# Kernel tuning notes

Hardware: AMD Instinct MI355X
Metric: run time of the kernel (lower is better)

Reference implementation:

```python
import jax, jax.numpy as jnp
from jax import lax
import numpy as np

D_MODEL = 1024
BATCH = 8
SEQ = 8192
DEPTH = 2

GRID_W = 64
CTX_LEN = 256
N_BRANCH = 3
GLA_HEADS = 4
GLA_DK = 64
GLA_DV = 128
GLA_GATE_RANK = 16
GLA_GATE_NORM = 16.0
GLA_CHUNK = 64
MLA_HEADS = 8
MLA_Q_LORA = 256
MLA_KV_LORA = 128
MLA_NOPE = 64
MLA_ROPE = 32
MLA_DV = 64
ROPE_THETA = 10000.0
ROPE_FREQS = MLA_ROPE // 4
Q_BLOCK = 128
SC_W = 512
D_FF = 2816
NORM_EPS = 1e-6
IN_SIZES = (GLA_HEADS * GLA_DK, GLA_HEADS * GLA_DK, GLA_HEADS * GLA_DV, GLA_HEADS * GLA_DV,
            2 * GLA_GATE_RANK, MLA_Q_LORA, MLA_KV_LORA, MLA_ROPE, SC_W, SC_W, SC_W,
            N_BRANCH * D_MODEL)
IN_W = sum(IN_SIZES)


def rms_norm(x, g):
    xf = x.astype(jnp.float32)
    y = xf * lax.rsqrt(jnp.mean(xf * xf, axis=-1, keepdims=True) + NORM_EPS)
    return (y * g).astype(x.dtype)


def modulate(h, shift, scale):
    return h * (1.0 + scale) + shift


def flip(t):
    return jnp.flip(t, axis=1)


def split_proj(p):
    idx = np.cumsum(IN_SIZES)[:-1].tolist()
    return jnp.split(p, idx, axis=-1)


def dwconv3(u, w):
    L = u.shape[1]
    up = jnp.pad(u, ((0, 0), (1, 1), (0, 0)))
    return up[:, 0:L] * w[0] + up[:, 1:L + 1] * w[1] + up[:, 2:L + 2] * w[2]


def axial_rope(rows):
    row = jnp.repeat(jnp.arange(rows, dtype=jnp.float32), GRID_W)
    col = jnp.tile(jnp.arange(GRID_W, dtype=jnp.float32), rows)
    inv = ROPE_THETA ** (-jnp.arange(ROPE_FREQS, dtype=jnp.float32) / ROPE_FREQS)
    ang = jnp.stack([row[:, None] * inv, col[:, None] * inv], axis=1)
    return jnp.cos(ang), jnp.sin(ang)


def apply_rope(x, cos, sin):
    xr = x.reshape(x.shape[:-1] + (2, 2, ROPE_FREQS)).astype(jnp.float32)
    x0, x1 = xr[..., 0, :], xr[..., 1, :]
    out = jnp.stack([x0 * cos - x1 * sin, x1 * cos + x0 * sin], axis=-2)
    return out.reshape(x.shape).astype(x.dtype)


def gla_heads(t, dh):
    return t.reshape(t.shape[0], t.shape[1], GLA_HEADS, dh)


def gla_log_decay(lr, w2, b2):
    z = (lr @ w2 + b2).astype(jnp.float32)
    return gla_heads(jax.nn.log_sigmoid(z) / GLA_GATE_NORM, GLA_DK)


def gla_chunked(q, k, v, log_a, s0):
    B, L, H, DK = q.shape
    DV = v.shape[-1]
    nc = L // GLA_CHUNK
    to_chunks = lambda t: t.reshape(B, nc, GLA_CHUNK, H, t.shape[-1])
    qc, kc, vc = to_chunks(q), to_chunks(k), to_chunks(v)
    b = jnp.cumsum(to_chunks(log_a).astype(jnp.float32), axis=2)
    b_last = b[:, :, -1:]
    q_in = qc * jnp.exp(b)
    k_in = kc * jnp.exp(-b)
    k_st = kc * jnp.exp(b_last - b)
    lower = jnp.tril(jnp.ones((GLA_CHUNK, GLA_CHUNK), dtype=bool))
    a_intra = jnp.where(lower, jnp.einsum('bnihd,bnjhd->bnhij', q_in, k_in), 0.0)
    o_intra = jnp.einsum('bnhij,bnjhv->bnihv', a_intra, vc)
    u = jnp.einsum('bnjhd,bnjhv->bnhdv', k_st, vc)
    decay = jnp.exp(b_last[:, :, 0])

    def step(s, xs):
        q_n, d_n, u_n = xs
        o_n = jnp.einsum('bihd,bhdv->bihv', q_n, s)
        return d_n[..., None] * s + u_n, o_n

    s_fin, o_inter = lax.scan(step, s0.astype(jnp.float32),
                              (q_in.swapaxes(0, 1), decay.swapaxes(0, 1), u.swapaxes(0, 1)))
    o = o_intra + o_inter.swapaxes(0, 1)
    return o.reshape(B, L, H, DV).astype(v.dtype), s_fin


def gla_final_state(k, v, log_a):
    b = jnp.cumsum(log_a.astype(jnp.float32), axis=1)
    return jnp.einsum('blhd,blhv->bhdv', k * jnp.exp(b[:, -1:] - b), v)


def gla_branch(q_a, k_a, v_a, r_a, alr, lp, s_f0, s_b0):
    B, L = q_a.shape[:2]
    q = gla_heads(q_a, GLA_DK) * GLA_DK ** -0.5
    k = gla_heads(k_a, GLA_DK)
    v = gla_heads(v_a, GLA_DV)
    lr_f, lr_b = jnp.split(alr, 2, axis=-1)
    la_f = gla_log_decay(lr_f, lp['w_gk2'][0], lp['b_gk2'][0])
    la_b = gla_log_decay(lr_b, lp['w_gk2'][1], lp['b_gk2'][1])
    o_f, _ = gla_chunked(q, k, v, la_f, s_f0)
    o_b, _ = gla_chunked(flip(q), flip(k), flip(v), flip(la_b), s_b0)
    o = rms_norm(o_f + flip(o_b), lp['gla_norm_g'].reshape(GLA_HEADS, GLA_DV))
    return (o.reshape(B, L, GLA_HEADS * GLA_DV) * jax.nn.silu(r_a)) @ lp['w_br_a']


def mla_q(cq, lp, rope):
    B, L = cq.shape[:2]
    q = (rms_norm(cq, lp['mla_q_norm_g']) @ lp['w_uq']).reshape(B, L, MLA_HEADS, MLA_NOPE + MLA_ROPE)
    if rope is not None:
        q_rope = apply_rope(q[..., MLA_NOPE:], rope[0][:, None], rope[1][:, None])
        q = jnp.concatenate([q[..., :MLA_NOPE], q_rope], axis=-1)
    return q * (MLA_NOPE + MLA_ROPE) ** -0.5


def mla_kv(ckv, kr, lp, rope):
    B, L = ckv.shape[:2]
    kv = (rms_norm(ckv, lp['mla_kv_norm_g']) @ lp['w_ukv']).reshape(B, L, MLA_HEADS, MLA_NOPE + MLA_DV)
    k_nope, v = kv[..., :MLA_NOPE], kv[..., MLA_NOPE:]
    if rope is not None:
        kr = apply_rope(kr, rope[0], rope[1])
    k_rope = jnp.broadcast_to(kr[:, :, None, :], (B, L, MLA_HEADS, MLA_ROPE))
    return jnp.concatenate([k_nope, k_rope], axis=-1), v


def softmax_attend(q, k, v):
    s = jnp.einsum('bqhd,bkhd->bhqk', q, k).astype(jnp.float32)
    p = jax.nn.softmax(s, axis=-1).astype(v.dtype)
    return jnp.einsum('bhqk,bkhv->bqhv', p, v)


def blocked_attend(q, k, v):
    B, L, H, Dq = q.shape
    qb = q.reshape(B, L // Q_BLOCK, Q_BLOCK, H, Dq).swapaxes(0, 1)
    o = lax.map(lambda qq: softmax_attend(qq, k, v), qb)
    return o.swapaxes(0, 1).reshape(B, L, H, v.shape[-1])


def short_conv_branch(sb, sc, sx, lp):
    return (sb * dwconv3(sc * sx, lp['sc_w'])) @ lp['w_br_c']


def merge_branches(y_a, y_b, y_c, gates, lp):
    g_a, g_b, g_c = jnp.split(jax.nn.sigmoid(gates), N_BRANCH, axis=-1)
    return (g_a * y_a + g_b * y_b + g_c * y_c) @ lp['w_o']


def context_memory(proj_c, lp):
    _, k_a, v_a, _, alr, _, ckv, kr, _, _, _, _ = split_proj(proj_c)
    k = gla_heads(k_a, GLA_DK)
    v = gla_heads(v_a, GLA_DV)
    lr_f, lr_b = jnp.split(alr, 2, axis=-1)
    s_f = gla_final_state(k, v, gla_log_decay(lr_f, lp['w_gk2'][0], lp['b_gk2'][0]))
    s_b = gla_final_state(flip(k), flip(v), flip(gla_log_decay(lr_b, lp['w_gk2'][1], lp['b_gk2'][1])))
    k_m, v_m = mla_kv(ckv, kr, lp, None)
    return (k_m, v_m, s_f, s_b)


def latent_mixers(proj, lp, rope, mem):
    k_ctx, v_ctx, s_f, s_b = mem
    q_a, k_a, v_a, r_a, alr, cq, ckv, kr, sb, sc, sx, gates = split_proj(proj)
    y_a = gla_branch(q_a, k_a, v_a, r_a, alr, lp, s_f, s_b)
    q = mla_q(cq, lp, rope)
    k, v = mla_kv(ckv, kr, lp, rope)
    o = blocked_attend(q, jnp.concatenate([k, k_ctx], axis=1), jnp.concatenate([v, v_ctx], axis=1))
    y_b = o.reshape(o.shape[0], o.shape[1], MLA_HEADS * MLA_DV) @ lp['w_br_b']
    y_c = short_conv_branch(sb, sc, sx, lp)
    return merge_branches(y_a, y_b, y_c, gates, lp)


def context_mixers(proj_c, lp, mem):
    k_ctx, v_ctx, _, _ = mem
    q_a, k_a, v_a, r_a, alr, cq, _, _, sb, sc, sx, gates = split_proj(proj_c)
    zero = jnp.zeros((proj_c.shape[0], GLA_HEADS, GLA_DK, GLA_DV), jnp.float32)
    y_a = gla_branch(q_a, k_a, v_a, r_a, alr, lp, zero, zero)
    o = softmax_attend(mla_q(cq, lp, None), k_ctx, v_ctx)
    y_b = o.reshape(o.shape[0], o.shape[1], MLA_HEADS * MLA_DV) @ lp['w_br_b']
    y_c = short_conv_branch(sb, sc, sx, lp)
    return merge_branches(y_a, y_b, y_c, gates, lp)


def conv_ffn(h, lp):
    g = dwconv3(h @ lp['w_ffn_gate'], lp['ffn_conv_w']) + lp['ffn_conv_b']
    return (jax.nn.silu(g) * (h @ lp['w_ffn_up'])) @ lp['w_ffn_down']


def setup_inputs(seed: int = 0) -> dict:
    key = jax.random.key(seed)
    ks = iter(jax.random.split(key, 32))

    def nrm(shape, scale):
        return jax.random.normal(next(ks), shape, jnp.float32) * scale

    def gain(shape):
        return 1.0 + nrm(shape, 0.05)

    L = DEPTH
    D = D_MODEL
    return {
        'x': nrm((BATCH, SEQ, D), 1.0),
        'c': nrm((BATCH, D), 1.0),
        'ctx': nrm((BATCH, CTX_LEN, D), 1.0),
        'c_ctx': nrm((D,), 1.0),
        'w_ada': nrm((L, D, 6 * D), 0.5 * D ** -0.5),
        'b_ada': nrm((L, 6 * D), 0.02),
        'norm1_g': gain((L, D)),
        'w_in': nrm((L, D, IN_W), D ** -0.5),
        'w_gk2': nrm((L, 2, GLA_GATE_RANK, GLA_HEADS * GLA_DK), GLA_GATE_RANK ** -0.5),
        'b_gk2': nrm((L, 2, GLA_HEADS * GLA_DK), 0.1),
        'gla_norm_g': gain((L, GLA_HEADS * GLA_DV)),
        'mla_q_norm_g': gain((L, MLA_Q_LORA)),
        'w_uq': nrm((L, MLA_Q_LORA, MLA_HEADS * (MLA_NOPE + MLA_ROPE)), MLA_Q_LORA ** -0.5),
        'mla_kv_norm_g': gain((L, MLA_KV_LORA)),
        'w_ukv': nrm((L, MLA_KV_LORA, MLA_HEADS * (MLA_NOPE + MLA_DV)), MLA_KV_LORA ** -0.5),
        'sc_w': nrm((L, 3, SC_W), 3 ** -0.5),
        'w_br_a': nrm((L, GLA_HEADS * GLA_DV, D), (GLA_HEADS * GLA_DV) ** -0.5),
        'w_br_b': nrm((L, MLA_HEADS * MLA_DV, D), (MLA_HEADS * MLA_DV) ** -0.5),
        'w_br_c': nrm((L, SC_W, D), SC_W ** -0.5),
        'w_o': nrm((L, D, D), D ** -0.5),
        'norm2_g': gain((L, D)),
        'w_ffn_gate': nrm((L, D, D_FF), D ** -0.5),
        'w_ffn_up': nrm((L, D, D_FF), D ** -0.5),
        'ffn_conv_w': nrm((L, 3, D_FF), 3 ** -0.5),
        'ffn_conv_b': nrm((L, D_FF), 0.02),
        'w_ffn_down': nrm((L, D_FF, D), D_FF ** -0.5),
        'final_norm_g': gain((D,)),
    }


def reference(x, c, ctx, c_ctx, w_ada, b_ada, norm1_g, w_in, w_gk2, b_gk2, gla_norm_g,
              mla_q_norm_g, w_uq, mla_kv_norm_g, w_ukv, sc_w, w_br_a, w_br_b, w_br_c, w_o,
              norm2_g, w_ffn_gate, w_ffn_up, ffn_conv_w, ffn_conv_b, w_ffn_down, final_norm_g):
    rows = x.shape[1] // GRID_W
    rope = axial_rope(rows)
    xc = ctx
    for l in range(DEPTH):
        last = l == DEPTH - 1
        lp = {
            'w_gk2': w_gk2[l], 'b_gk2': b_gk2[l], 'gla_norm_g': gla_norm_g[l],
            'mla_q_norm_g': mla_q_norm_g[l], 'w_uq': w_uq[l],
            'mla_kv_norm_g': mla_kv_norm_g[l], 'w_ukv': w_ukv[l], 'sc_w': sc_w[l],
            'w_br_a': w_br_a[l], 'w_br_b': w_br_b[l], 'w_br_c': w_br_c[l], 'w_o': w_o[l],
            'w_ffn_gate': w_ffn_gate[l], 'w_ffn_up': w_ffn_up[l], 'ffn_conv_w': ffn_conv_w[l],
            'ffn_conv_b': ffn_conv_b[l], 'w_ffn_down': w_ffn_down[l],
        }
        mod = jax.nn.silu(c) @ w_ada[l] + b_ada[l]
        mod_c = jax.nn.silu(c_ctx) @ w_ada[l] + b_ada[l]
        sh1, sc1, g1, sh2, sc2, g2 = jnp.split(mod[:, None, :], 6, axis=-1)
# ... rest of the reference not shown
```

## Files before the change

kernel.hip:

```cpp
#include <hip/hip_runtime.h>
#include <hip/hip_cooperative_groups.h>
#include <cstdio>
#include <cstdint>
namespace cg = cooperative_groups;

typedef unsigned short u16;
typedef __attribute__((ext_vector_type(8))) short bf16x8;
typedef __attribute__((ext_vector_type(4))) float f32x4;
typedef __attribute__((ext_vector_type(16))) float f32x16;

#ifndef SINGLE_LAUNCH
#define SINGLE_LAUNCH 1
#endif

constexpr int DM = 1024, SEQ = 8192, CTXL = 256, NBATCH = 8, INW = 6592, INWP = 6656, DFF = 2816;
constexpr int C_QA = 0, C_KA = 256, C_VA = 512, C_RA = 1024, C_ALR = 1536, C_CQ = 1568, C_CKV = 1824,
              C_KR = 1952, C_SB = 1984, C_SC = 2496, C_SX = 3008, C_GATE = 3520;
constexpr int NKEY = SEQ + CTXL;
constexpr int NCHUNK = NKEY / 64;
constexpr float EPS = 1e-6f;
constexpr int LDS_BYTES = 65536 + 256;
constexpr int SLOT_OFF = 65536;
constexpr int NPH_PER = 11;
constexpr int NBG = 4;
// ... 77 lines not shown
__device__ __forceinline__ float sigmoid_f(float x) { return 1.f / (1.f + __expf(-x)); }

__device__ __forceinline__ void rowinfo(int r, int NB, int& bl, int& pos, int& isctx) {
  const int nl = NB * SEQ;
  if (r < nl) { bl = r >> 13; pos = r & (SEQ - 1); isctx = 0; }
  else { const int rc = r - nl; bl = rc >> 8; pos = rc & (CTXL - 1); isctx = 1; }
}
__device__ __forceinline__ int chunk_row(int bl, int cidx, int NB) {
  return cidx < 128 ? bl * SEQ + cidx * 64 : NB * SEQ + bl * CTXL + (cidx - 128) * 64;
}

template <class CntF, class BodyF>
__device__ __forceinline__ void run_q8(int* ctr8, CntF cntf, BodyF body) {
  volatile int* slot = (volatile int*)(smem + SLOT_OFF);
  int q = blockIdx.x & 7, tries = 0, item;
  __syncthreads();
  if (threadIdx.x == 0) {
    int v = atomicAdd(&ctr8[q], 1);
    while (v >= cntf(q) && tries < 8) { q = (q + 1) & 7; ++tries; if (tries < 8) v = atomicAdd(&ctr8[q], 1); }
    slot[0] = (tries < 8) ? v : -1; slot[1] = q; slot[2] = tries;
  }
  __syncthreads();
  item = slot[0]; q = slot[1]; tries = slot[2];
  while (item >= 0) {
    int nxt = 0;
    if (threadIdx.x == 0) nxt = atomicAdd(&ctr8[q], 1);
    body(q, item);
    __syncthreads();
    if (threadIdx.x == 0) {
      int qq = q, t = tries;
      while (nxt >= cntf(qq) && t < 8) { qq = (qq + 1) & 7; ++t; if (t < 8) nxt = atomicAdd(&ctr8[qq], 1); }
      slot[0] = (t < 8) ? nxt : -1; slot[1] = qq; slot[2] = t;
    }
    __syncthreads();
    item = slot[0]; q = slot[1]; tries = slot[2];
  }
}
#define QA_CNT(N) [=](int q_) { return ((N) - q_ + 7) >> 3; }
#define QA_ID(q_, j_) ((j_) * 8 + (q_))

__device__ __forceinline__ int opaque_tid() {
  int t = threadIdx.x;
  asm volatile("" : "+v"(t));
  return t;
}
#define TIDX opaque_tid()
__device__ __forceinline__ float wave_sum(float v) {
  v += __shfl_xor(v, 32); v += __shfl_xor(v, 16); v += __shfl_xor(v, 8);
  v += __shfl_xor(v, 4); v += __shfl_xor(v, 2); v += __shfl_xor(v, 1);
  return v;
}

__device__ __forceinline__ int lds_byte(int r, int c) {
  const int st = (r >> 4) * 2 + (c >> 5), rr = r & 15, cc = c & 31, ob = rr * 64 + cc * 2;
  return st * 1024 + (ob ^ (((ob >> 9) & 1) << 5));
}
__device__ __forceinline__ void stage_rc(int b, int& R, int& C) {
  const int st = b >> 10, sb = b & 1023, swz = sb ^ (((sb >> 9) & 1) << 5);
  R = (st >> 1) * 16 + (swz >> 6); C = (st & 1) * 32 + ((swz & 63) >> 1);
}

__device__ __forceinline__ void glds16(const void* g, void* l) {
  __builtin_amdgcn_global_load_lds((const __attribute__((address_space(1))) unsigned*)g,
                                   (__attribute__((address_space(3))) unsigned*)l, 16, 0, 0);
}

template <int NWI>
__device__ __forceinline__ void gemm_core(const u16* __restrict__ X, int ldx, const u16* __restrict__ W, int ldw,
                                          int K, f32x4 (&acc)[NWI][4]) {
  const int tid = TIDX, lane = tid & 63, wid = tid >> 6;
  const int wr = wid >> 1, wc = wid & 1, fr = lane & 15, fq = lane >> 4;
#pragma unroll
  for (int a = 0; a < NWI; ++a)
#pragma unroll
    for (int b = 0; b < 4; ++b) acc[a][b] = f32x4{0.f, 0.f, 0.f, 0.f};
  const int srow = tid >> 3, schunk = (tid & 7) ^ ((tid >> 4) & 7);
  const u16* xg = X + (size_t)srow * ldx + schunk * 8;
  const u16* wg = W + (size_t)srow * ldw + schunk * 8;
  const int xs = 32 * ldx, ws_ = 32 * ldw;
  const int g = fr >> 1;
  const int lo0 = fr * 128 + ((fq ^ g) << 4), lo1 = fr * 128 + (((fq ^ g) ^ 4) << 4);
  const char* xb = smem + wr * 8192;
  const char* wb = smem + 16384 + wc * (NWI * 2048);
  char* sdst = smem + tid * 16;
  const int nt = K >> 6;
  __syncthreads();
#pragma unroll
  for (int i = 0; i < 4; ++i) {
    glds16(xg + i * xs, sdst + i * 4096);
    if (i < NWI) glds16(wg + i * ws_, sdst + 16384 + i * 4096);
  }
  for (int kt = 0; kt < nt; ++kt) {
    asm volatile("s_waitcnt vmcnt(0)" ::: "memory");
    __syncthreads();
    const int cb = (kt & 1) * 32768;
    if (kt + 1 < nt) {
      const int nb = 32768 - cb;
      const int ko = (kt + 1) * 64;
#pragma unroll
      for (int i = 0; i < 4; ++i) {
        glds16(xg + i * xs + ko, sdst + nb + i * 4096);
        if (i < NWI) glds16(wg + i * ws_ + ko, sdst + nb + 16384 + i * 4096);
      }
    }
    bf16x8 wf[2][NWI], xf[2][4];
#pragma unroll
    for (int i = 0; i < NWI; ++i) {
      wf[0][i] = *(const bf16x8*)(wb + cb + i * 2048 + lo0);
      wf[1][i] = *(const bf16x8*)(wb + cb + i * 2048 + lo1);
    }
#pragma unroll
    for (int i = 0; i < 4; ++i) {
      xf[0][i] = *(const bf16x8*)(xb + cb + i * 2048 + lo0);
      xf[1][i] = *(const bf16x8*)(xb + cb + i * 2048 + lo1);
    }
    __builtin_amdgcn_sched_barrier(0);
#pragma unroll
    for (int k = 0; k < 2; ++k)
#pragma unroll
      for (int wi = 0; wi < NWI; ++wi)
#pragma unroll
        for (int xi = 0; xi < 4; ++xi)
          acc[wi][xi] = __builtin_amdgcn_mfma_f32_16x16x32_bf16(wf[k][wi], xf[k][xi], acc[wi][xi], 0, 0, 0);
    __builtin_amdgcn_sched_barrier(0);
  }
}

#define EPI_VARS const int tid_ = TIDX, lane_ = tid_ & 63, wid_ = tid_ >> 6; \
  const int wr_ = wid_ >> 1, wc_ = wid_ & 1, fr_ = lane_ & 15, fq_ = lane_ >> 4; (void)fq_; (void)fr_; (void)wr_; (void)wc_;
#define EPI_TR(xi) (wr_ * 64 + (xi) * 16 + fr_)
#define EPI_NN(wi) (wc_ * 64 + (wi) * 16 + fq_ * 4)

template <int NWI>
__device__ __forceinline__ void store_tile_bf16(const uint2 (&o)[NWI][4], u16* dst_wave, size_t ld) {
  constexpr int RB = NWI * 32, CPR = RB / 16;
  const int tid = TIDX, lane = tid & 63, wid = tid >> 6, fr = lane & 15, fq = lane >> 4;
  char* lb = smem + wid * 8192;
#pragma unroll
  for (int wi = 0; wi < NWI; ++wi)
#pragma unroll
    for (int xi = 0; xi < 4; ++xi) {
      const int r = xi * 16 + fr, c = wi * 2 + (fq >> 1);
      *(uint2*)(lb + r * RB + ((c ^ (r & (CPR - 1))) << 4) + (fq & 1) * 8) = o[wi][xi];
    }
#pragma unroll
  for (int it = 0; it < CPR; ++it) {
    const int idx = it * 64 + lane, row = idx / CPR, c = idx % CPR;
    const uint4 v = *(const uint4*)(lb + row * RB + ((c ^ (row & (CPR - 1))) << 4));
    *(uint4*)(dst_wave + (size_t)row * ld + c * 8) = v;
  }
}

__device__ __forceinline__ void tile_order(int t, int MT, int NT, int& mt, int& nt) {
  constexpr int GM = 8;
  const int band = t / (GM * NT), rem = t - band * GM * NT;
  const int m0 = band * GM;
  const int gsz = min(GM, MT - m0);
  nt = rem / gsz; mt = m0 + rem - nt * gsz;
}

__device__ __forceinline__ int mlo(int q, int MT) { return (q * MT) >> 3; }
#define GEMM_CNT(MT, NT) [=](int q_) { return (mlo(q_ + 1, MT) - mlo(q_, MT)) * (NT); }

__device__ __forceinline__ float* xrow_ptr(const Params& p, int g, int r) {
  int bl, pos, isctx; rowinfo(r, NBG, bl, pos, isctx);
  const int b = g * NBG + bl;
  return isctx ? p.xc + ((size_t)b * CTXL + pos) * DM : p.out + ((size_t)b * SEQ + pos) * DM;
}
__device__ __forceinline__ const float* xsrc_row_ptr(const Params& p, int g, int r, int from_input) {
  int bl, pos, isctx; rowinfo(r, NBG, bl, pos, isctx);
  const int b = g * NBG + bl;
  if (from_input) return isctx ? p.in[2] + ((size_t)b * CTXL + pos) * DM : p.in[0] + ((size_t)b * SEQ + pos) * DM;
  return isctx ? p.xc + ((size_t)b * CTXL + pos) * DM : p.out + ((size_t)b * SEQ + pos) * DM;
}
__device__ __forceinline__ int mod_index(const Params& p, int g, int r) {
  int bl, pos, isctx; rowinfo(r, NBG, bl, pos, isctx);
  return isctx ? 8 : g * NBG + bl;
}

__device__ void conv_tile(const float* __restrict__ src, int K, int N, u16* __restrict__ dst,
                          const float* __restrict__ scale, int ktile, int ntile) {
  float* tile = (float*)smem;
  const int tid = TIDX;
  const int k0 = ktile * 64, n0 = ntile * 64;
  const bool valid = n0 < N;
  if (valid) {
    const int kk = tid >> 4, n4 = (tid & 15) * 4;
#pragma unroll
    for (int i = 0; i < 4; ++i) {
      const int k = kk + 16 * i;
      const float4 v = *(const float4*)(src + (size_t)(k0 + k) * N + n0 + n4);
      const float s = scale ? scale[k0 + k] : 1.f;
      tile[k * 65 + n4 + 0] = v.x * s; tile[k * 65 + n4 + 1] = v.y * s;
      tile[k * 65 + n4 + 2] = v.z * s; tile[k * 65 + n4 + 3] = v.w * s;
    }
  }
  __syncthreads();
  const int nn = tid >> 3, k8 = (tid & 7) * 8;
#pragma unroll
  for (int i = 0; i < 2; ++i) {
    const int n = nn + 32 * i;
    uint4 o = make_uint4(0, 0, 0, 0);
    if (valid) {
      o.x = pack2(tile[(k8 + 0) * 65 + n], tile[(k8 + 1) * 65 + n]);
      o.y = pack2(tile[(k8 + 2) * 65 + n], tile[(k8 + 3) * 65 + n]);
      o.z = pack2(tile[(k8 + 4) * 65 + n], tile[(k8 + 5) * 65 + n]);
      o.w = pack2(tile[(k8 + 6) * 65 + n], tile[(k8 + 7) * 65 + n]);
    }
    *(uint4*)(dst + (size_t)(n0 + n) * K + k0 + k8) = o;
  }
}

__device__ void sincos_d(double a, double& s, double& c) {
  const double k = rint(a * 0.6366197723675814);
  double r = fma(-k, 1.5707963267948966, a);
  r = fma(-k, 6.123233995736766e-17, r);
  const int q = ((int)k) & 3;
  const double r2 = r * r;
  const double sp = r * (1.0 + r2 * (-1.0 / 6 + r2 * (1.0 / 120 + r2 * (-1.0 / 5040 + r2 * (1.0 / 362880 + r2 * (-1.0 / 39916800 + r2 * (1.0 / 6227020800.0)))))));
  const double cp = 1.0 + r2 * (-0.5 + r2 * (1.0 / 24 + r2 * (-1.0 / 720 + r2 * (1.0 / 40320 + r2 * (-1.0 / 3628800 + r2 * (1.0 / 479001600.0 + r2 * (-1.0 / 87178291200.0)))))));
  s = (q == 0) ? sp : (q == 1) ? cp : (q == 2) ? -sp : -cp;
  c = (q == 0) ? cp : (q == 1) ? -sp : (q == 2) ? -cp : sp;
}

constexpr int CV_WIN = 0, CV_UQ = 1664, CV_UKV = 1712, CV_BRA = 1744, CV_BRB = 1872, CV_BRC = 2000,
              CV_WO = 2128, CV_GATE = 2384, CV_UP = 3088, CV_DN = 3792, CV_LAYER = 4496;
constexpr int P0_CONV = 2 * CV_LAYER, P0_ADA = 2 * 192, P0_TOTAL = P0_CONV + P0_ADA + 1;

__device__ void phase0(const Params& p, int* ctr) {
  run_q8(ctr, QA_CNT(P0_TOTAL), [&](int q_, int j_) {
    const int it = QA_ID(q_, j_);
    const int tid = TIDX;
    if (it < P0_CONV) {
      const int l = it / CV_LAYER, j = it % CV_LAYER;
      u16* wl = p.wt + (size_t)l * W_LAYER;
      if (j < CV_UQ)       { const int jj = j - CV_WIN;  conv_tile(p.in[7] + (size_t)l * 1024 * INW, 1024, INW, wl + W_IN, nullptr, jj / 104, jj % 104); }
      else if (j < CV_UKV) { const int jj = j - CV_UQ;   conv_tile(p.in[12] + (size_t)l * 256 * 768, 256, 768, wl + W_UQ, p.in[11] + l * 256, jj / 12, jj % 12); }
      else if (j < CV_BRA) { const int jj = j - CV_UKV;  conv_tile(p.in[14] + (size_t)l * 128 * 1024, 128, 1024, wl + W_UKV, p.in[13] + l * 128, jj / 16, jj % 16); }
      else if (j < CV_BRB) { const int jj = j - CV_BRA;  conv_tile(p.in[16] + (size_t)l * 512 * 1024, 512, 1024, wl + W_BRA, nullptr, jj / 16, jj % 16); }
      else if (j < CV_BRC) { const int jj = j - CV_BRB;  conv_tile(p.in[17] + (size_t)l * 512 * 1024, 512, 1024, wl + W_BRB, nullptr, jj / 16, jj % 16); }
      else if (j < CV_WO)  { const int jj = j - CV_BRC;  conv_tile(p.in[18] + (size_t)l * 512 * 1024, 512, 1024, wl + W_BRC, nullptr, jj / 16, jj % 16); }
      else if (j < CV_GATE){ const int jj = j - CV_WO;   conv_tile(p.in[19] + (size_t)l * 1024 * 1024, 1024, 1024, wl + W_O, nullptr, jj / 16, jj % 16); }
      else if (j < CV_UP)  { const int jj = j - CV_GATE; conv_tile(p.in[21] + (size_t)l * 1024 * DFF, 1024, DFF, wl + W_GU, nullptr, jj / 44, jj % 44); }
      else if (j < CV_DN)  { const int jj = j - CV_UP;   conv_tile(p.in[22] + (size_t)l * 1024 * DFF, 1024, DFF, wl + W_GU + (size_t)DFF * 1024, nullptr, jj / 44, jj % 44); }
      else                 { const int jj = j - CV_DN;   conv_tile(p.in[25] + (size_t)l * DFF * 1024, DFF, 1024, wl + W_DN, nullptr, jj / 16, jj % 16); }
    } else if (it < P0_CONV + P0_ADA) {
      const int a = it - P0_CONV, l = a / 192, cg_ = a % 192;
      float* sc = (float*)smem;
      float* red = sc + 9 * 1024;
      for (int e = tid; e < 9 * 1024; e += 256) {
        const int v = e >> 10, k = e & 1023;
        const float cv = (v < 8) ? p.in[1][v * 1024 + k] : p.in[3][k];
        sc[e] = cv / (1.f + expf(-cv));
      }
      __syncthreads();
      const int kg = tid >> 5, cn = tid & 31;
      const float* wa = p.in[4] + (size_t)l * 1024 * 6144 + cg_ * 32 + cn;
      float a0 = 0, a1 = 0, a2 = 0, a3 = 0, a4 = 0, a5 = 0, a6 = 0, a7 = 0, a8 = 0;
#pragma unroll 8
      for (int i = 0; i < 128; ++i) {
        const int k = kg + 8 * i;
        const float w = wa[(size_t)k * 6144];
        a0 += sc[k] * w; a1 += sc[1024 + k] * w; a2 += sc[2048 + k] * w; a3 += sc[3072 + k] * w;
        a4 += sc[4096 + k] * w; a5 += sc[5120 + k] * w; a6 += sc[6144 + k] * w; a7 += sc[7168 + k] * w;
        a8 += sc[8192 + k] * w;
      }
      float* rr = red + kg * 288 + cn;
      rr[0] = a0; rr[32] = a1; rr[64] = a2; rr[96] = a3; rr[128] = a4; rr[160] = a5; rr[192] = a6; rr[224] = a7; rr[256] = a8;
      __syncthreads();
      for (int e = tid; e < 288; e += 256) {
        float s = 0.f;
#pragma unroll
        for (int g8 = 0; g8 < 8; ++g8) s += red[g8 * 288 + e];
        const int v = e >> 5, n = cg_ * 32 + (e & 31);
        p.mod[((size_t)l * 9 + v) * 6144 + n] = s + p.in[5][l * 6144 + n];
      }
    } else {
      for (int e = tid; e < 1024; e += 256) {
        const int pos = e >> 3, f = e & 7;
        const float inv = (f == 0) ? 1.0f : (f == 1) ? 0.31622776601683794f : (f == 2) ? 0.1f : (f == 3) ? 0.031622776601683794f
                        : (f == 4) ? 0.01f : (f == 5) ? 0.0031622776601683794f : (f == 6) ? 0.001f : 0.00031622776601683794f;
        const float ang = (float)pos * inv;
        double s, c; sincos_d((double)ang, s, c);
        p.rope[e * 2] = (float)c; p.rope[e * 2 + 1] = (float)s;
      }
    }
  });
}

__device__ void phase_norm(const Params& p, int l, int g, int which, int* ctr) {
  const int nitems = (which == 1 && l == 1) ? NBG * SEQ / 16 : RG / 16;
  const float* gam = (which == 0 ? p.in[6] : p.in[20]) + l * DM;
  const int shoff = which == 0 ? 0 : 3072, scoff = which == 0 ? 1024 : 4096;
  const int from_input = (which == 0 && l == 0);
  for (int it = blockIdx.x; it < nitems; it += gridDim.x) {
    const int lane = TIDX & 63, wid = TIDX >> 6;
    const int r0 = it * 16 + wid * 4;
    const float* xr = xsrc_row_ptr(p, g, r0, from_input);
    const float* mrow = p.mod + ((size_t)l * 9 + mod_index(p, g, r0)) * 6144;
    float4 v[4][4], gg[4], sh[4], sc[4];
#pragma unroll
    for (int rr = 0; rr < 4; ++rr)
#pragma unroll
      for (int i = 0; i < 4; ++i) v[rr][i] = *(const float4*)(xr + (size_t)rr * DM + lane * 4 + i * 256);
#pragma unroll
    for (int i = 0; i < 4; ++i) {
      const int c = lane * 4 + i * 256;
      gg[i] = *(const float4*)(gam + c); sh[i] = *(const float4*)(mrow + shoff + c); sc[i] = *(const float4*)(mrow + scoff + c);
    }
#pragma unroll
    for (int rr = 0; rr < 4; ++rr) {
      float ss = 0.f;
#pragma unroll
      for (int i = 0; i < 4; ++i)
        ss += v[rr][i].x * v[rr][i].x + v[rr][i].y * v[rr][i].y + v[rr][i].z * v[rr][i].z + v[rr][i].w * v[rr][i].w;
      ss = wave_sum(ss);
      const float rstd = rsqrtf(ss * (1.f / 1024.f) + EPS);
#pragma unroll
      for (int i = 0; i < 4; ++i) {
        const int c = lane * 4 + i * 256;
        uint2 o;
        o.x = pack2(v[rr][i].x * rstd * gg[i].x * (1.f + sc[i].x) + sh[i].x, v[rr][i].y * rstd * gg[i].y * (1.f + sc[i].y) + sh[i].y);
        o.y = pack2(v[rr][i].z * rstd * gg[i].z * (1.f + sc[i].z) + sh[i].z, v[rr][i].w * rstd * gg[i].w * (1.f + sc[i].w) + sh[i].w);
        *(uint2*)(p.h + (size_t)(r0 + rr) * DM + c) = o;
      }
    }
  }
}

__device__ void phase_proj(const Params& p, int l, int* ctr) {
  const int MT = RG / 128, NT = INWP / 128;
  const u16* W = p.wt + (size_t)l * W_LAYER + W_IN;
  run_q8(ctr, GEMM_CNT(MT, NT), [&](int q_, int j_) {
    int mt, nt; tile_order(j_, mlo(q_ + 1, MT) - mlo(q_, MT), NT, mt, nt); mt += mlo(q_, MT);
    f32x4 acc[4][4];
    gemm_core<4>(p.h + (size_t)mt * 128 * DM, DM, W + (size_t)nt * 128 * DM, DM, DM, acc);
    EPI_VARS
    uint2 o[4][4];
#pragma unroll
    for (int wi = 0; wi < 4; ++wi)
#pragma unroll
      for (int xi = 0; xi < 4; ++xi) {
        o[wi][xi].x = pack2(acc[wi][xi][0], acc[wi][xi][1]); o[wi][xi].y = pack2(acc[wi][xi][2], acc[wi][xi][3]);
      }
    if (nt * 128 + wc_ * 64 < INW)
      store_tile_bf16<4>(o, p.proj + (size_t)(mt * 128 + wr_ * 64) * INW + nt * 128 + wc_ * 64, INW);
  });
}

__device__ void postproj_rows(const Params& p, int l, int it) {
  const int lane = TIDX & 63, wid = TIDX >> 6;
  const float* scw = p.in[15] + (size_t)l * 3 * 512;
  for (int rr = 0; rr < 4; ++rr) {
    const int r = it * 16 + wid * 4 + rr;
    int bl, pos, isctx; rowinfo(r, NBG, bl, pos, isctx);
    const u16* pr = p.proj + (size_t)r * INW;
    const int Lr = isctx ? CTXL : SEQ;
    const int c0 = lane * 8;
    const uint2 u_cq = *(const uint2*)(pr + C_CQ + lane * 4);
    const unsigned u_ckv = *(const unsigned*)(pr + C_CKV + lane * 2);
    const u16 u_kr = pr[C_KR + (lane & 31)];
    const uint4 sb = *(const uint4*)(pr + C_SB + c0);
    const uint4 sc1 = *(const uint4*)(pr + C_SC + c0);
    const uint4 sx1 = *(const uint4*)(pr + C_SX + c0);
    uint4 sc0 = make_uint4(0, 0, 0, 0), sx0 = sc0, sc2 = sc0, sx2 = sc0;
    if (pos > 0) { sc0 = *(const uint4*)(pr - INW + C_SC + c0); sx0 = *(const uint4*)(pr - INW + C_SX + c0); }
    if (pos < Lr - 1) { sc2 = *(const uint4*)(pr + INW + C_SC + c0); sx2 = *(const uint4*)(pr + INW + C_SX + c0); }
    {
      const uint2 u = u_cq;
      const float a = bflo(u.x), b = bfhi(u.x), c = bflo(u.y), d = bfhi(u.y);
      float ss = wave_sum(a * a + b * b + c * c + d * d);
      if (lane == 0) p.rstdq[r] = rsqrtf(ss * (1.f / 256.f) + EPS);
    }
    {
      const unsigned u = u_ckv;
      const float a = bflo(u), b = bfhi(u);
      float ss = wave_sum(a * a + b * b);
      if (lane == 0) p.rstdkv[r] = rsqrtf(ss * (1.f / 128.f) + EPS);
    }
    {
      const int idx = lane & 31;
      const float val = bf2f(u_kr);
      const float partner = __shfl_xor(val, 8);
      float o = val;
      if (!isctx) {
        const int axis = idx >> 4, half = (idx >> 3) & 1, f = idx & 7;
        const int pa = axis ? (pos & 63) : (pos >> 6);
        const float c = p.rope[(pa * 8 + f) * 2], s = p.rope[(pa * 8 + f) * 2 + 1];
        o = half ? (val * c + partner * s) : (val * c - partner * s);
      }
      const int j = isctx ? SEQ + pos : pos;
      const u16 ob = f2bf(o);
      if (lane < 32) {
#pragma unroll
        for (int hd = 0; hd < 8; ++hd)
          p.kf[((size_t)(bl * 8 + hd) * NKEY + j) * 96 + 64 + idx] = ob;
      }
    }
    {
      const float4 w0a = *(const float4*)(scw + c0), w0b = *(const float4*)(scw + c0 + 4);
// ... 149 lines not shown
  const int e0 = sl * 1024 + tid * 4;
  const int dk = e0 & 63;
  const float* U = (const float*)p.h;
  f32x4 S = {0.f, 0.f, 0.f, 0.f};
  for (int s0 = 0; s0 < NCHUNK; s0 += 12) {
    f32x4 u4[12], d4[12];
#pragma unroll
    for (int j = 0; j < 12; ++j) {
      const int step = s0 + j;
      const int cidx = dir ? (NCHUNK - 1 - step) : (step < 4 ? 128 + step : step - 4);
      const size_t base = ((size_t)(bl * NCHUNK + cidx) * 4 + h) * 2 + dir;
      u4[j] = *(const f32x4*)(U + base * 8192 + e0);
      d4[j] = *(const f32x4*)(p.dec + base * 64 + dk);
    }
#pragma unroll
    for (int j = 0; j < 12; ++j) {
      const int step = s0 + j;
      const int cidx = dir ? (NCHUNK - 1 - step) : (step < 4 ? 128 + step : step - 4);
      const size_t base = ((size_t)(bl * NCHUNK + cidx) * 4 + h) * 2 + dir;
      uint2 o; o.x = pack2(S[0], S[1]); o.y = pack2(S[2], S[3]);
      *(uint2*)(p.ss + base * 8192 + e0) = o;
      S = d4[j] * S + u4[j];
    }
  }
}

__device__ void q_tile(const Params& p, int l, int t) {
  const int MT = RG / 128;
  const int nt = t / MT, mt = t % MT;
  f32x4 acc[4][4];
  gemm_core<4>(p.proj + (size_t)mt * 128 * INW + C_CQ, INW, p.wt + (size_t)l * W_LAYER + W_UQ + (size_t)nt * 128 * 256, 256, 256, acc);
  EPI_VARS
  const float QS = 0.10206207261596577f * 1.4426950408889634f;
  int bl, pos0, isctx; rowinfo(mt * 128, NBG, bl, pos0, isctx);
  float rsq[4];
  uint2 qo[4][4];
#pragma unroll
  for (int xi = 0; xi < 4; ++xi) rsq[xi] = p.rstdq[mt * 128 + EPI_TR(xi)] * QS;
#pragma unroll
  for (int xi = 0; xi < 4; ++xi) {
    const int tr = EPI_TR(xi), r = mt * 128 + tr, pos = pos0 + tr;
    const float rs = rsq[xi];
#pragma unroll
    for (int wi = 0; wi < 4; ++wi) {
      const int n16 = (nt * 128 + wc_ * 64 + wi * 16) >> 4;
      const int m6 = n16 % 6;
      float v0 = acc[wi][xi][0] * rs, v1 = acc[wi][xi][1] * rs, v2 = acc[wi][xi][2] * rs, v3 = acc[wi][xi][3] * rs;
      if (m6 >= 4 && !isctx) {
        const float p0 = __shfl_xor(v0, 32), p1 = __shfl_xor(v1, 32), p2 = __shfl_xor(v2, 32), p3 = __shfl_xor(v3, 32);
        const int pa = (m6 == 5) ? (pos & 63) : (pos >> 6);
        const int f0 = (fq_ & 1) * 4;
        const float* rp = p.rope + (pa * 8 + f0) * 2;
        const float4 cs01 = *(const float4*)rp, cs23 = *(const float4*)(rp + 4);
        const float sg = (fq_ >= 2) ? 1.f : -1.f;
        v0 = v0 * cs01.x + sg * p0 * cs01.y;
        v1 = v1 * cs01.z + sg * p1 * cs01.w;
        v2 = v2 * cs23.x + sg * p2 * cs23.y;
        v3 = v3 * cs23.z + sg * p3 * cs23.w;
      }
      qo[wi][xi].x = pack2(v0, v1); qo[wi][xi].y = pack2(v2, v3);
    }
  }
  store_tile_bf16<4>(qo, p.q + (size_t)(mt * 128 + wr_ * 64) * 768 + nt * 128 + wc_ * 64, 768);
}

__device__ void kv_tile(const Params& p, int l, int t) {
  const int MT = RG / 128;
  const int nt = t / MT, mt = t % MT;
  f32x4 acc[4][4];
  gemm_core<4>(p.proj + (size_t)mt * 128 * INW + C_CKV, INW, p.wt + (size_t)l * W_LAYER + W_UKV + (size_t)nt * 128 * 128, 128, 128, acc);
  EPI_VARS
  int bl, pos0, isctx; rowinfo(mt * 128, NBG, bl, pos0, isctx);
  const int j0 = isctx ? SEQ + pos0 : pos0;
  float rskv[4];
#pragma unroll
  for (int xi = 0; xi < 4; ++xi) rskv[xi] = p.rstdkv[mt * 128 + EPI_TR(xi)];
#pragma unroll
  for (int xi = 0; xi < 4; ++xi) {
    const int tr = EPI_TR(xi), r = mt * 128 + tr, j = j0 + tr;
    const float rs = rskv[xi];
#pragma unroll
    for (int wi = 0; wi < 4; ++wi) {
      const int wn = EPI_NN(wi);
      const float v0 = acc[wi][xi][0] * rs, v1 = acc[wi][xi][1] * rs, v2 = acc[wi][xi][2] * rs, v3 = acc[wi][xi][3] * rs;
      if (wc_ == 0) {
        uint2 o; o.x = pack2(v0, v1); o.y = pack2(v2, v3);
        *(uint2*)(p.kf + ((size_t)(bl * 8 + nt) * NKEY + j) * 96 + wn) = o;
      } else {
        u16* vp = p.vt + ((size_t)(bl * 8 + nt) * 64 + (wn - 64)) * NKEY + j;
        vp[0] = f2bf(v0); vp[NKEY] = f2bf(v1); vp[2 * NKEY] = f2bf(v2); vp[3 * NKEY] = f2bf(v3);
      }
    }
  }
}

__device__ void phase_qkv(const Params& p, int l, int* ctr) {
  const int MT = RG / 128;
  const int n_scan = NBG * 64, n_q = MT * 6, n_kv = MT * 8;
  run_q8(ctr, QA_CNT(n_scan + n_q + n_kv), [&](int q_, int j_) {
    const int it = QA_ID(q_, j_);
    if (it < n_scan) gla_scan(p, it);
    else if (it < n_scan + n_q) q_tile(p, l, it - n_scan);
    else kv_tile(p, l, it - n_scan - n_q);
  });
}

__device__ __forceinline__ bf16x8 pack8(const f32x16& a, int o) {
  union { bf16x8 v; unsigned u[4]; } r;
  r.u[0] = pack2(a[o + 0], a[o + 1]); r.u[1] = pack2(a[o + 2], a[o + 3]);
  r.u[2] = pack2(a[o + 4], a[o + 5]); r.u[3] = pack2(a[o + 6], a[o + 7]);
  return r.v;
}
__device__ __forceinline__ bf16x8 ld2x8(const u16* p0) {
  union { bf16x8 v; uint2 u[2]; } r;
  r.u[0] = *(const uint2*)p0; r.u[1] = *(const uint2*)(p0 + 8);
  return r.v;
}

__device__ void attn_item(const Params& p, int it) {
  const int tid = TIDX, lane = tid & 63, wid = tid >> 6, l31 = lane & 31, hh = lane >> 5;
  const int qb = it % 66, bh = it / 66, h = bh & 7, bl = bh >> 3;
  const int r0 = qb < 64 ? bl * SEQ + qb * 128 : NBG * SEQ + bl * CTXL + (qb - 64) * 128;
  const int kt0 = qb < 64 ? 0 : 128;
  const int nkt = NCHUNK - kt0;
  constexpr int KROW = 208, VROW = 144, BUFB = 64 * KROW + 64 * VROW;
  bf16x8 qf[6];
  {
    const u16* qp = p.q + (size_t)(r0 + 32 * wid + l31) * 768 + h * 96 + 8 * hh;
#pragma unroll
    for (int s = 0; s < 6; ++s) qf[s] = *(const bf16x8*)(qp + 16 * s);
  }
  const u16* kbase = p.kf + (size_t)bh * NKEY * 96;
  const u16* vbase = p.vt + (size_t)bh * 64 * NKEY;
  uint4 kr0, kr1, kr2, vr0, vr1;
  const int kdst0 = (tid / 12) * KROW + (tid % 12) * 16;
  const int kdst1 = ((tid + 256) / 12) * KROW + ((tid + 256) % 12) * 16;
  const int kdst2 = ((tid + 512) / 12) * KROW + ((tid + 512) % 12) * 16;
  const int vdst0 = 64 * KROW + (tid >> 3) * VROW + (tid & 7) * 16;
  const int vdst1 = vdst0 + 32 * VROW;
  const int vsrc0 = (tid >> 3) * NKEY + (tid & 7) * 8;
  const int vsrc1 = vsrc0 + 32 * NKEY;
  {
    const u16* kp = kbase + (size_t)kt0 * 64 * 96 + tid * 8;
    kr0 = *(const uint4*)(kp); kr1 = *(const uint4*)(kp + 2048); kr2 = *(const uint4*)(kp + 4096);
    vr0 = *(const uint4*)(vbase + vsrc0 + kt0 * 64); vr1 = *(const uint4*)(vbase + vsrc1 + kt0 * 64);
    *(uint4*)(smem + kdst0) = kr0; *(uint4*)(smem + kdst1) = kr1; *(uint4*)(smem + kdst2) = kr2;
    *(uint4*)(smem + vdst0) = vr0; *(uint4*)(smem + vdst1) = vr1;
  }
  __builtin_amdgcn_s_waitcnt(0x0F70);
  __syncthreads();
  f32x16 oacc[2];
#pragma unroll
  for (int e = 0; e < 16; ++e) { oacc[0][e] = 0.f; oacc[1][e] = 0.f; }
  float m_run = -1e30f, l_run = 0.f;
  for (int t = 0; t < nkt; ++t) {
    const int cur = t & 1;
    {
      const int tn = kt0 + min(t + 1, nkt - 1);
      const u16* kp = kbase + (size_t)tn * 64 * 96 + tid * 8;
      kr0 = *(const uint4*)(kp); kr1 = *(const uint4*)(kp + 2048); kr2 = *(const uint4*)(kp + 4096);
      vr0 = *(const uint4*)(vbase + vsrc0 + tn * 64); vr1 = *(const uint4*)(vbase + vsrc1 + tn * 64);
    }
    __builtin_amdgcn_sched_barrier(0);
    const char* Kl = smem + cur * BUFB;
    const char* Vl = Kl + 64 * KROW;
    f32x16 sacc[2];
#pragma unroll
    for (int kb = 0; kb < 2; ++kb) {
#pragma unroll
      for (int e = 0; e < 16; ++e) sacc[kb][e] = 0.f;
#pragma unroll
      for (int s = 0; s < 6; ++s) {
        const bf16x8 a = *(const bf16x8*)(Kl + (32 * kb + l31) * KROW + 32 * s + 16 * hh);
        sacc[kb] = __builtin_amdgcn_mfma_f32_32x32x16_bf16(a, qf[s], sacc[kb], 0, 0, 0);
      }
    }
    float mx = sacc[0][0];
#pragma unroll
    for (int e = 1; e < 16; ++e) mx = fmaxf(mx, sacc[0][e]);
#pragma unroll
    for (int e = 0; e < 16; ++e) mx = fmaxf(mx, sacc[1][e]);
    {
      const unsigned mu = __float_as_uint(mx);
      const auto sw = __builtin_amdgcn_permlane32_swap(mu, mu, false, false);
      mx = fmaxf(__uint_as_float(sw[0]), __uint_as_float(sw[1]));
    }
    if (!__all(mx - m_run <= 8.f)) {
      const float m_new = fmaxf(m_run, mx);
      const float alpha = __builtin_amdgcn_exp2f(m_run - m_new);
      m_run = m_new;
      l_run *= alpha;
#pragma unroll
      for (int e = 0; e < 16; ++e) { oacc[0][e] *= alpha; oacc[1][e] *= alpha; }
    }
    float ps = 0.f;
#pragma unroll
    for (int kb = 0; kb < 2; ++kb)
#pragma unroll
      for (int e = 0; e < 16; ++e) { const float pv = __builtin_amdgcn_exp2f(sacc[kb][e] - m_run); sacc[kb][e] = pv; ps += pv; }
    l_run += ps;
#pragma unroll
    for (int kb = 0; kb < 2; ++kb)
#pragma unroll
      for (int s2 = 0; s2 < 2; ++s2) {
        const bf16x8 pfr = pack8(sacc[kb], 8 * s2);
#pragma unroll
        for (int dt = 0; dt < 2; ++dt) {
          const bf16x8 a = ld2x8((const u16*)(Vl + (32 * dt + l31) * VROW) + 32 * kb + 16 * s2 + 4 * hh);
          oacc[dt] = __builtin_amdgcn_mfma_f32_32x32x16_bf16(a, pfr, oacc[dt], 0, 0, 0);
        }
      }
    __builtin_amdgcn_sched_barrier(0);
    {
      char* nb = smem + (cur ^ 1) * BUFB;
      *(uint4*)(nb + kdst0) = kr0; *(uint4*)(nb + kdst1) = kr1; *(uint4*)(nb + kdst2) = kr2;
      *(uint4*)(nb + vdst0) = vr0; *(uint4*)(nb + vdst1) = vr1;
    }
    __syncthreads();
  }
  l_run += __shfl_xor(l_run, 32);
  const float inv = 1.f / l_run;
  u16* op = p.h + (size_t)RG * 512 + (size_t)(r0 + 32 * wid + l31) * 512 + h * 64;
#pragma unroll
  for (int dt = 0; dt < 2; ++dt)
#pragma unroll
    for (int gq_ = 0; gq_ < 4; ++gq_) {
      const int dv0 = 32 * dt + 8 * gq_ + 4 * hh;
      uint2 o;
      o.x = pack2(oacc[dt][4 * gq_ + 0] * inv, oacc[dt][4 * gq_ + 1] * inv);
      o.y = pack2(oacc[dt][4 * gq_ + 2] * inv, oacc[dt][4 * gq_ + 3] * inv);
      *(uint2*)(op + dv0) = o;
    }
}

__device__ void gla_out(const Params& p, int l, int it) {
  const int tid = TIDX, lane = tid & 63, wid = tid >> 6, l31 = lane & 31, hh = lane >> 5;
  const int bl = it / (NCHUNK * 4), rem = it % (NCHUNK * 4), cidx = rem >> 2, h = rem & 3;
  const int r0 = chunk_row(bl, cidx, NBG);
  u16* tiles = (u16*)smem;
  u16* vT = (u16*)(smem + 36864);
  float* part = (float*)(smem + 55296);
  {
    const int t = tid >> 2, c16 = (tid & 3) * 16;
#pragma unroll
    for (int a = 0; a < 4; ++a) {
      const u16* src = p.gq + (size_t)a * RG * 256 + (size_t)(r0 + t) * 256 + h * 64 + c16;
      const uint4 u0 = *(const uint4*)src, u1 = *(const uint4*)(src + 8);
      u16* d = tiles + a * 4608 + t * 72 + c16;
      *(uint4*)d = u0; *(uint4*)(d + 8) = u1;
    }
    const int dvc = (tid & 3) * 32;
    const u16* vp = p.proj + (size_t)(r0 + t) * INW + C_VA + h * 128 + dvc;
#pragma unroll
    for (int i = 0; i < 4; ++i) {
      const uint4 vv = *(const uint4*)(vp + i * 8);
      u16* dst = vT + (size_t)(dvc + i * 8) * 72 + t;
      dst[0] = (u16)(vv.x & 0xffff); dst[72] = (u16)(vv.x >> 16);
      dst[144] = (u16)(vv.y & 0xffff); dst[216] = (u16)(vv.y >> 16);
      dst[288] = (u16)(vv.z & 0xffff); dst[360] = (u16)(vv.z >> 16);
      dst[432] = (u16)(vv.w & 0xffff); dst[504] = (u16)(vv.w >> 16);
    }
  }
  const int itl = wid & 1, dvh = wid >> 1;
  const size_t cb = ((size_t)(bl * NCHUNK + cidx) * 4 + h) * 2;
  bf16x8 sfr[2][2][4];
#pragma unroll
  for (int dir = 0; dir < 2; ++dir)
#pragma unroll
    for (int dt = 0; dt < 2; ++dt)
#pragma unroll
      for (int s4 = 0; s4 < 4; ++s4)
        sfr[dir][dt][s4] = *(const bf16x8*)(p.ss + (cb + dir) * 8192 + (64 * dvh + 32 * dt + l31) * 64 + 16 * s4 + 8 * hh);
  __syncthreads();
  f32x16 oacc[2];
#pragma unroll
  for (int e = 0; e < 16; ++e) { oacc[0][e] = 0.f; oacc[1][e] = 0.f; }
#pragma unroll
  for (int dir = 0; dir < 2; ++dir) {
    const u16* Qt = tiles + (dir * 2) * 4608;
    const u16* Kt = tiles + (dir * 2 + 1) * 4608;
    bf16x8 qfr[4];
#pragma unroll
    for (int s = 0; s < 4; ++s) qfr[s] = *(const bf16x8*)(Qt + (32 * itl + l31) * 72 + 16 * s + 8 * hh);
    f32x16 aacc[2];
#pragma unroll
    for (int jt = 0; jt < 2; ++jt) {
#pragma unroll
      for (int e = 0; e < 16; ++e) aacc[jt][e] = 0.f;
#pragma unroll
      for (int s = 0; s < 4; ++s) {
        const bf16x8 a = *(const bf16x8*)(Kt + (32 * jt + l31) * 72 + 16 * s + 8 * hh);
        aacc[jt] = __builtin_amdgcn_mfma_f32_32x32x16_bf16(a, qfr[s], aacc[jt], 0, 0, 0);
      }
      const int i_tok = 32 * itl + l31;
#pragma unroll
      for (int e = 0; e < 16; ++e) {
        const int j_tok = 32 * jt + (e & 3) + 8 * (e >> 2) + 4 * hh;
        const bool keep = dir ? (j_tok >= i_tok) : (j_tok <= i_tok);
        if (!keep) aacc[jt][e] = 0.f;
      }
    }
#pragma unroll
    for (int dt = 0; dt < 2; ++dt) {
      const int dvrow = 64 * dvh + 32 * dt + l31;
#pragma unroll
      for (int jt = 0; jt < 2; ++jt)
#pragma unroll
        for (int s2 = 0; s2 < 2; ++s2) {
          const bf16x8 pfr = pack8(aacc[jt], 8 * s2);
          const bf16x8 a = ld2x8(vT + dvrow * 72 + 32 * jt + 16 * s2 + 4 * hh);
          oacc[dt] = __builtin_amdgcn_mfma_f32_32x32x16_bf16(a, pfr, oacc[dt], 0, 0, 0);
        }
#pragma unroll
      for (int s = 0; s < 4; ++s) {
        oacc[dt] = __builtin_amdgcn_mfma_f32_32x32x16_bf16(sfr[dir][dt][s], qfr[s], oacc[dt], 0, 0, 0);
      }
    }
  }
  float ss = 0.f;
#pragma unroll
  for (int e = 0; e < 16; ++e) ss += oacc[0][e] * oacc[0][e] + oacc[1][e] * oacc[1][e];
  ss += __shfl_xor(ss, 32);
  if (hh == 0) part[wid * 32 + l31] = ss;
  __syncthreads();
  const float totss = part[wid * 32 + l31] + part[(wid ^ 2) * 32 + l31];
  const float rstd = rsqrtf(totss * (1.f / 128.f) + EPS);
  const int r = r0 + 32 * itl + l31;
  const float* gam = p.in[10] + l * 512 + h * 128;
  u16* aa = p.h;
#pragma unroll
  for (int dt = 0; dt < 2; ++dt)
#pragma unroll
    for (int gq_ = 0; gq_ < 4; ++gq_) {
      const int dv0 = 64 * dvh + 32 * dt + 8 * gq_ + 4 * hh;
      const uint2 ra = *(const uint2*)(p.proj + (size_t)r * INW + C_RA + h * 128 + dv0);
      const float4 g4 = *(const float4*)(gam + dv0);
      uint2 o;
      o.x = pack2(oacc[dt][4 * gq_ + 0] * rstd * g4.x * silu_f(bflo(ra.x)), oacc[dt][4 * gq_ + 1] * rstd * g4.y * silu_f(bfhi(ra.x)));
      o.y = pack2(oacc[dt][4 * gq_ + 2] * rstd * g4.z * silu_f(bflo(ra.y)), oacc[dt][4 * gq_ + 3] * rstd * g4.w * silu_f(bfhi(ra.y)));
      *(uint2*)(aa + (size_t)r * 512 + h * 128 + dv0) = o;
    }
}

__device__ void phase_attn(const Params& p, int l, int* ctr) {
  const int nqb = (l == 1) ? 64 : 66, nck = (l == 1) ? 128 : NCHUNK;
  const int per_q = NBG * nqb;
  const int n_gla = NBG * nck * 4;
  run_q8(ctr, [=](int q_) { return per_q + ((n_gla - q_ + 7) >> 3); }, [&](int q_, int j_) {
    if (j_ < per_q) attn_item(p, ((j_ / nqb) * 8 + q_) * 66 + (j_ % nqb));
    else {
      const int gi = QA_ID(q_, j_ - per_q);
      gla_out(p, l, (gi / (nck * 4)) * (NCHUNK * 4) + gi % (nck * 4));
// ... 397 lines not shown
```

Before: 13.77 ms.

## Batch weight conversion tiles, shrink GEMM band grouping, fold max into MFMA accumulator

Weight conversion in phase0 now has each work item process four 64-wide column tiles. All global loads are issued up front to overlap latency, the scale loads are hoisted, and phase0 item order is changed so the adaLN items come first. The GEMM tile swizzle band height drops from 8 to 4. In the MLA attention loop, the running max is folded into the MFMA accumulator init so the per-element subtraction before exp2 disappears, with the rescale handling the first tile and later overflow explicitly. The conversion change raises register use, and the softmax rewrite changes the numerical path.

After: 13.67 ms. No clear change (-0.7%).

```diff
diff --git a/kernel.hip b/kernel.hip
--- a/kernel.hip
+++ b/kernel.hip
@@ -253,7 +253,7 @@
 }
 
 __device__ __forceinline__ void tile_order(int t, int MT, int NT, int& mt, int& nt) {
-  constexpr int GM = 8;
+  constexpr int GM = 4;
   const int band = t / (GM * NT), rem = t - band * GM * NT;
   const int m0 = band * GM;
   const int gsz = min(GM, MT - m0);
@@ -279,36 +279,47 @@
   return isctx ? 8 : g * NBG + bl;
 }
 
-__device__ void conv_tile(const float* __restrict__ src, int K, int N, u16* __restrict__ dst,
-                          const float* __restrict__ scale, int ktile, int ntile) {
+__device__ void conv_tile4(const float* __restrict__ src, int K, int N, u16* __restrict__ dst,
+                           const float* __restrict__ scale, int ktile, int ngrp) {
   float* tile = (float*)smem;
   const int tid = TIDX;
-  const int k0 = ktile * 64, n0 = ntile * 64;
-  const bool valid = n0 < N;
-  if (valid) {
-    const int kk = tid >> 4, n4 = (tid & 15) * 4;
+  const int k0 = ktile * 64;
+  const int kk = tid >> 4, n4 = (tid & 15) * 4;
+  float4 v[4][4];
+  float sc[4];
+#pragma unroll
+  for (int i = 0; i < 4; ++i) sc[i] = scale ? scale[k0 + kk + 16 * i] : 1.f;
+#pragma unroll
+  for (int t = 0; t < 4; ++t) {
+    const int n0 = (ngrp * 4 + t) * 64;
+#pragma unroll
+    for (int i = 0; i < 4; ++i) {
+      v[t][i] = make_float4(0.f, 0.f, 0.f, 0.f);
+      if (n0 < N) v[t][i] = *(const float4*)(src + (size_t)(k0 + kk + 16 * i) * N + n0 + n4);
+    }
+  }
+  const int nn = tid >> 3, k8 = (tid & 7) * 8;
+#pragma unroll
+  for (int t = 0; t < 4; ++t) {
+    const int n0 = (ngrp * 4 + t) * 64;
+    __syncthreads();
 #pragma unroll
     for (int i = 0; i < 4; ++i) {
       const int k = kk + 16 * i;
-      const float4 v = *(const float4*)(src + (size_t)(k0 + k) * N + n0 + n4);
-      const float s = scale ? scale[k0 + k] : 1.f;
-      tile[k * 65 + n4 + 0] = v.x * s; tile[k * 65 + n4 + 1] = v.y * s;
-      tile[k * 65 + n4 + 2] = v.z * s; tile[k * 65 + n4 + 3] = v.w * s;
-    }
-  }
-  __syncthreads();
-  const int nn = tid >> 3, k8 = (tid & 7) * 8;
-#pragma unroll
-  for (int i = 0; i < 2; ++i) {
-    const int n = nn + 32 * i;
-    uint4 o = make_uint4(0, 0, 0, 0);
-    if (valid) {
+      tile[k * 65 + n4 + 0] = v[t][i].x * sc[i]; tile[k * 65 + n4 + 1] = v[t][i].y * sc[i];
+      tile[k * 65 + n4 + 2] = v[t][i].z * sc[i]; tile[k * 65 + n4 + 3] = v[t][i].w * sc[i];
+    }
+    __syncthreads();
+#pragma unroll
+    for (int i = 0; i < 2; ++i) {
+      const int n = nn + 32 * i;
+      uint4 o;
       o.x = pack2(tile[(k8 + 0) * 65 + n], tile[(k8 + 1) * 65 + n]);
       o.y = pack2(tile[(k8 + 2) * 65 + n], tile[(k8 + 3) * 65 + n]);
       o.z = pack2(tile[(k8 + 4) * 65 + n], tile[(k8 + 5) * 65 + n]);
       o.w = pack2(tile[(k8 + 6) * 65 + n], tile[(k8 + 7) * 65 + n]);
-    }
-    *(uint4*)(dst + (size_t)(n0 + n) * K + k0 + k8) = o;
+      *(uint4*)(dst + (size_t)(n0 + n) * K + k0 + k8) = o;
+    }
   }
 }
 
@@ -324,29 +335,30 @@
   c = (q == 0) ? cp : (q == 1) ? -sp : (q == 2) ? -cp : sp;
 }
 
-constexpr int CV_WIN = 0, CV_UQ = 1664, CV_UKV = 1712, CV_BRA = 1744, CV_BRB = 1872, CV_BRC = 2000,
-              CV_WO = 2128, CV_GATE = 2384, CV_UP = 3088, CV_DN = 3792, CV_LAYER = 4496;
+constexpr int CV_WIN = 0, CV_UQ = 416, CV_UKV = 428, CV_BRA = 436, CV_BRB = 468, CV_BRC = 500,
+              CV_WO = 532, CV_GATE = 596, CV_UP = 772, CV_DN = 948, CV_LAYER = 1124;
 constexpr int P0_CONV = 2 * CV_LAYER, P0_ADA = 2 * 192, P0_TOTAL = P0_CONV + P0_ADA + 1;
 
 __device__ void phase0(const Params& p, int* ctr) {
   run_q8(ctr, QA_CNT(P0_TOTAL), [&](int q_, int j_) {
     const int it = QA_ID(q_, j_);
     const int tid = TIDX;
-    if (it < P0_CONV) {
-      const int l = it / CV_LAYER, j = it % CV_LAYER;
+    if (it >= P0_ADA + 1) {
+      const int ci = it - (P0_ADA + 1);
+      const int l = ci / CV_LAYER, j = ci % CV_LAYER;
       u16* wl = p.wt + (size_t)l * W_LAYER;
-      if (j < CV_UQ)       { const int jj = j - CV_WIN;  conv_tile(p.in[7] + (size_t)l * 1024 * INW, 1024, INW, wl + W_IN, nullptr, jj / 104, jj % 104); }
-      else if (j < CV_UKV) { const int jj = j - CV_UQ;   conv_tile(p.in[12] + (size_t)l * 256 * 768, 256, 768, wl + W_UQ, p.in[11] + l * 256, jj / 12, jj % 12); }
-      else if (j < CV_BRA) { const int jj = j - CV_UKV;  conv_tile(p.in[14] + (size_t)l * 128 * 1024, 128, 1024, wl + W_UKV, p.in[13] + l * 128, jj / 16, jj % 16); }
-      else if (j < CV_BRB) { const int jj = j - CV_BRA;  conv_tile(p.in[16] + (size_t)l * 512 * 1024, 512, 1024, wl + W_BRA, nullptr, jj / 16, jj % 16); }
-      else if (j < CV_BRC) { const int jj = j - CV_BRB;  conv_tile(p.in[17] + (size_t)l * 512 * 1024, 512, 1024, wl + W_BRB, nullptr, jj / 16, jj % 16); }
-      else if (j < CV_WO)  { const int jj = j - CV_BRC;  conv_tile(p.in[18] + (size_t)l * 512 * 1024, 512, 1024, wl + W_BRC, nullptr, jj / 16, jj % 16); }
-      else if (j < CV_GATE){ const int jj = j - CV_WO;   conv_tile(p.in[19] + (size_t)l * 1024 * 1024, 1024, 1024, wl + W_O, nullptr, jj / 16, jj % 16); }
-      else if (j < CV_UP)  { const int jj = j - CV_GATE; conv_tile(p.in[21] + (size_t)l * 1024 * DFF, 1024, DFF, wl + W_GU, nullptr, jj / 44, jj % 44); }
-      else if (j < CV_DN)  { const int jj = j - CV_UP;   conv_tile(p.in[22] + (size_t)l * 1024 * DFF, 1024, DFF, wl + W_GU + (size_t)DFF * 1024, nullptr, jj / 44, jj % 44); }
-      else                 { const int jj = j - CV_DN;   conv_tile(p.in[25] + (size_t)l * DFF * 1024, DFF, 1024, wl + W_DN, nullptr, jj / 16, jj % 16); }
-    } else if (it < P0_CONV + P0_ADA) {
-      const int a = it - P0_CONV, l = a / 192, cg_ = a % 192;
+      if (j < CV_UQ)       { const int jj = j - CV_WIN;  conv_tile4(p.in[7] + (size_t)l * 1024 * INW, 1024, INW, wl + W_IN, nullptr, jj / 26, jj % 26); }
+      else if (j < CV_UKV) { const int jj = j - CV_UQ;   conv_tile4(p.in[12] + (size_t)l * 256 * 768, 256, 768, wl + W_UQ, p.in[11] + l * 256, jj / 3, jj % 3); }
+      else if (j < CV_BRA) { const int jj = j - CV_UKV;  conv_tile4(p.in[14] + (size_t)l * 128 * 1024, 128, 1024, wl + W_UKV, p.in[13] + l * 128, jj / 4, jj % 4); }
+      else if (j < CV_BRB) { const int jj = j - CV_BRA;  conv_tile4(p.in[16] + (size_t)l * 512 * 1024, 512, 1024, wl + W_BRA, nullptr, jj / 4, jj % 4); }
+      else if (j < CV_BRC) { const int jj = j - CV_BRB;  conv_tile4(p.in[17] + (size_t)l * 512 * 1024, 512, 1024, wl + W_BRB, nullptr, jj / 4, jj % 4); }
+      else if (j < CV_WO)  { const int jj = j - CV_BRC;  conv_tile4(p.in[18] + (size_t)l * 512 * 1024, 512, 1024, wl + W_BRC, nullptr, jj / 4, jj % 4); }
+      else if (j < CV_GATE){ const int jj = j - CV_WO;   conv_tile4(p.in[19] + (size_t)l * 1024 * 1024, 1024, 1024, wl + W_O, nullptr, jj / 4, jj % 4); }
+      else if (j < CV_UP)  { const int jj = j - CV_GATE; conv_tile4(p.in[21] + (size_t)l * 1024 * DFF, 1024, DFF, wl + W_GU, nullptr, jj / 11, jj % 11); }
+      else if (j < CV_DN)  { const int jj = j - CV_UP;   conv_tile4(p.in[22] + (size_t)l * 1024 * DFF, 1024, DFF, wl + W_GU + (size_t)DFF * 1024, nullptr, jj / 11, jj % 11); }
+      else                 { const int jj = j - CV_DN;   conv_tile4(p.in[25] + (size_t)l * DFF * 1024, DFF, 1024, wl + W_DN, nullptr, jj / 4, jj % 4); }
+    } else if (it < P0_ADA) {
+      const int a = it, l = a / 192, cg_ = a % 192;
       float* sc = (float*)smem;
       float* red = sc + 9 * 1024;
       for (int e = tid; e < 9 * 1024; e += 256) {
@@ -802,7 +814,7 @@
   f32x16 oacc[2];
 #pragma unroll
   for (int e = 0; e < 16; ++e) { oacc[0][e] = 0.f; oacc[1][e] = 0.f; }
-  float m_run = -1e30f, l_run = 0.f;
+  float m_run = 0.f, l_run = 0.f;
   for (int t = 0; t < nkt; ++t) {
     const int cur = t & 1;
     {
@@ -818,7 +830,7 @@
 #pragma unroll
     for (int kb = 0; kb < 2; ++kb) {
 #pragma unroll
-      for (int e = 0; e < 16; ++e) sacc[kb][e] = 0.f;
+      for (int e = 0; e < 16; ++e) sacc[kb][e] = -m_run;
 #pragma unroll
       for (int s = 0; s < 6; ++s) {
         const bf16x8 a = *(const bf16x8*)(Kl + (32 * kb + l31) * KROW + 32 * s + 16 * hh);
@@ -835,19 +847,19 @@
       const auto sw = __builtin_amdgcn_permlane32_swap(mu, mu, false, false);
       mx = fmaxf(__uint_as_float(sw[0]), __uint_as_float(sw[1]));
     }
-    if (!__all(mx - m_run <= 8.f)) {
-      const float m_new = fmaxf(m_run, mx);
-      const float alpha = __builtin_amdgcn_exp2f(m_run - m_new);
-      m_run = m_new;
+    if (t == 0 || !__all(mx <= 8.f)) {
+      const float d = (t == 0) ? mx : fmaxf(mx, 0.f);
+      const float alpha = __builtin_amdgcn_exp2f(-d);
+      m_run += d;
       l_run *= alpha;
 #pragma unroll
-      for (int e = 0; e < 16; ++e) { oacc[0][e] *= alpha; oacc[1][e] *= alpha; }
+      for (int e = 0; e < 16; ++e) { oacc[0][e] *= alpha; oacc[1][e] *= alpha; sacc[0][e] -= d; sacc[1][e] -= d; }
     }
     float ps = 0.f;
 #pragma unroll
     for (int kb = 0; kb < 2; ++kb)
 #pragma unroll
-      for (int e = 0; e < 16; ++e) { const float pv = __builtin_amdgcn_exp2f(sacc[kb][e] - m_run); sacc[kb][e] = pv; ps += pv; }
+      for (int e = 0; e < 16; ++e) { const float pv = __builtin_amdgcn_exp2f(sacc[kb][e]); sacc[kb][e] = pv; ps += pv; }
     l_run += ps;
 #pragma unroll
     for (int kb = 0; kb < 2; ++kb)
```
